# Optimization experiments

Measured on AMD Instinct MI355X. Metric: run time of the kernel, lower is better.

The kernel has to match this reference:

```python
import math
import jax
import jax.numpy as jnp
from jax import lax
import numpy as np


D_MODEL = 1024
BATCH = 4
SEQ = 8192
DEC_BATCH = 128
DEC_SEQ = 4
PAST_LEN = 16384

EPS = 1e-6
ROPE_THETA = 10000.0
N_MEM = 256
WINDOW = 128
A_HD = 64
A_HEADS = D_MODEL // 128
A_KV = A_HEADS // 4
A_GROUP = A_HEADS // A_KV
A_SCALE = A_HD ** -0.5
B_HEADS = D_MODEL // 256
B_DK = 128
B_DV = 128
CONV_W = 4
GDN_CHUNK = 64
B_CONV_CH = B_HEADS * (2 * B_DK + B_DV)
C_HEADS = 4
C_HD = 128
N_BRANCH = 3
BRANCH_W = A_HEADS * A_HD
D_FF = ((8 * D_MODEL + 3 * 256 - 1) // (3 * 256)) * 256


def _in_sizes():
    return [A_HEADS * A_HD, A_KV * A_HD, A_KV * A_HD,
            B_CONV_CH,
            B_HEADS, B_HEADS,
            B_HEADS * B_DV,
            C_HEADS * C_HD,
            N_BRANCH * D_MODEL]


def _split_points():
    return np.cumsum(_in_sizes())[:-1].tolist()


def _rms_norm(x, gain):
    xf = x.astype(jnp.float32)
    y = xf * lax.rsqrt(jnp.mean(xf * xf, axis=-1, keepdims=True) + EPS)
    return (y * gain.astype(jnp.float32)).astype(x.dtype)


def _l2norm(x):
    return x * lax.rsqrt(jnp.sum(x * x, axis=-1, keepdims=True) + EPS)


def _rope(x, pos):
    half = x.shape[-1] // 2
    inv = ROPE_THETA ** (-jnp.arange(half, dtype=jnp.float32) / half)
    ang = pos.astype(jnp.float32)[:, None] * inv[None, :]
    cos = jnp.cos(ang)[:, None, :]
    sin = jnp.sin(ang)[:, None, :]
    xf = x.astype(jnp.float32)
    x1, x2 = xf[..., :half], xf[..., half:]
    return jnp.concatenate([x1 * cos - x2 * sin, x2 * cos + x1 * sin], axis=-1).astype(x.dtype)


def _window_mask(qpos, kpos):
    d = qpos - kpos
    return (d >= 0) & (d < WINDOW) & (kpos >= 0)


def _sink_softmax(logits, sink):
    s = jnp.broadcast_to(sink.astype(jnp.float32).reshape(A_KV, A_GROUP, 1, 1), logits.shape[:-1] + (1,))
    p = jax.nn.softmax(jnp.concatenate([logits, s], axis=-1), axis=-1)
    return p[..., :-1]


def _swa_prompt(q, k, v, sink):
    Bsz, L = q.shape[:2]
    nb = L // WINDOW
    qb = q.reshape(Bsz, nb, WINDOW, A_KV, A_GROUP, A_HD)
    kb = k.reshape(Bsz, nb, WINDOW, A_KV, A_HD)
    vb = v.reshape(Bsz, nb, WINDOW, A_KV, A_HD)

    def with_prev(t):
        prev = jnp.concatenate([jnp.zeros_like(t[:, :1]), t[:, :-1]], axis=1)
        return jnp.concatenate([prev, t], axis=2)

    kk, vv = with_prev(kb), with_prev(vb)
    logits = jnp.einsum('bnqkgd,bnskd->bnkgqs', qb, kk, preferred_element_type=jnp.float32) * A_SCALE
    blk = jnp.arange(nb, dtype=jnp.int32)[:, None] * WINDOW
    qpos = blk + jnp.arange(WINDOW, dtype=jnp.int32)[None, :]
    kpos = blk - WINDOW + jnp.arange(2 * WINDOW, dtype=jnp.int32)[None, :]
    mask = _window_mask(qpos[:, :, None], kpos[:, None, :])
    logits = jnp.where(mask[None, :, None, None], logits, -jnp.inf)
    p = _sink_softmax(logits, sink)
    o = jnp.einsum('bnkgqs,bnskd->bnqkgd', p.astype(vv.dtype), vv)
    return o.reshape(Bsz, L, A_HEADS * A_HD)


def _swa_decode(q, k, v, win_k, win_v, sink, pos):
    Bsz, L = q.shape[:2]
    kk = jnp.concatenate([win_k.astype(k.dtype), k], axis=1)
    vv = jnp.concatenate([win_v.astype(v.dtype), v], axis=1)
    qg = q.reshape(Bsz, L, A_KV, A_GROUP, A_HD)
    logits = jnp.einsum('bqkgd,bskd->bkgqs', qg, kk, preferred_element_type=jnp.float32) * A_SCALE
    kpos = jnp.concatenate([pos[0] - WINDOW + jnp.arange(WINDOW, dtype=jnp.int32), pos])
    mask = _window_mask(pos[:, None], kpos[None, :])
    logits = jnp.where(mask, logits, -jnp.inf)
    p = _sink_softmax(logits, sink)
    o = jnp.einsum('bkgqs,bskd->bqkgd', p.astype(vv.dtype), vv)
    return o.reshape(Bsz, L, A_HEADS * A_HD), kk[:, -WINDOW:], vv[:, -WINDOW:]


def _gated_delta_rule(q, k, v, g, beta, state):
    Bsz, L, H, DK = q.shape
    DV = v.shape[-1]
    C = min(GDN_CHUNK, L)
    pad = (-L) % C
    N = (L + pad) // C

    def chunks(t):
        t = jnp.pad(t, [(0, 0), (0, pad)] + [(0, 0)] * (t.ndim - 2))
        t = t.reshape((Bsz, N, C) + t.shape[2:])
        return jnp.moveaxis(jnp.moveaxis(t, 1, 0), 3, 2)

    qc, kc, vc, gc, bc = chunks(q), chunks(k), chunks(v), chunks(g), chunks(beta)
    gcum = jnp.cumsum(gc, axis=-1)
    tri = jnp.tril(jnp.ones((C, C), dtype=bool))
    strict = jnp.tril(jnp.ones((C, C), dtype=bool), -1)
    decay = jnp.exp(jnp.where(tri, gcum[..., :, None] - gcum[..., None, :], -jnp.inf))
    kb = kc * bc[..., None]
    a = jnp.where(strict, jnp.einsum('nbhid,nbhjd->nbhij', kb, kc) * decay, 0.0)
    eye = jnp.eye(C, dtype=jnp.float32)
    rhs = jnp.concatenate([vc * bc[..., None], kb * jnp.exp(gcum)[..., None]], axis=-1)
    sol = lax.linalg.triangular_solve(a + eye, rhs, left_side=True, lower=True, unit_diagonal=True)
    u, w = sol[..., :DV], sol[..., DV:]
    qk = jnp.einsum('nbhid,nbhjd->nbhij', qc, kc) * decay

    def step(S, inp):
        q_i, k_i, u_i, w_i, qk_i, g_i = inp
        v_new = u_i - jnp.einsum('bhck,bhkv->bhcv', w_i, S)
        o_i = (jnp.einsum('bhck,bhkv->bhcv', q_i * jnp.exp(g_i)[..., None], S)
               + jnp.einsum('bhij,bhjv->bhiv', qk_i, v_new))
        g_last = g_i[..., -1]
        S = (S * jnp.exp(g_last)[..., None, None]
             + jnp.einsum('bhck,bhcv->bhkv', k_i * jnp.exp(g_last[..., None] - g_i)[..., None], v_new))
        return S, o_i

    S, o = lax.scan(step, state, (qc, kc, u, w, qk, gcum))
    o = jnp.swapaxes(jnp.moveaxis(o, 0, 1), 2, 3).reshape(Bsz, N * C, H, DV)[:, :L]
    return o, S


def _gdn_branch(qkv_raw, b_raw, a_raw, z, conv_hist, rec_state, conv_w, a_log, dt_bias, norm_w):
    Bsz, L, _ = qkv_raw.shape
    xx = jnp.concatenate([conv_hist.astype(qkv_raw.dtype), qkv_raw], axis=1)
    conv = sum(xx[:, i:i + L] * conv_w[i].astype(qkv_raw.dtype) for i in range(CONV_W))
    qkv = jax.nn.silu(conv).astype(jnp.float32)
    q, k, v = jnp.split(qkv, [B_HEADS * B_DK, 2 * B_HEADS * B_DK], axis=-1)
    q = _l2norm(q.reshape(Bsz, L, B_HEADS, B_DK)) * (B_DK ** -0.5)
    k = _l2norm(k.reshape(Bsz, L, B_HEADS, B_DK))
    v = v.reshape(Bsz, L, B_HEADS, B_DV)
    beta = jax.nn.sigmoid(b_raw.astype(jnp.float32))
    g = -jnp.exp(a_log.astype(jnp.float32)) * jax.nn.softplus(a_raw.astype(jnp.float32) + dt_bias.astype(jnp.float32))
    o, S = _gated_delta_rule(q, k, v, g, beta, rec_state.astype(jnp.float32))
    o = _rms_norm(o, norm_w) * jax.nn.silu(z.astype(jnp.float32).reshape(Bsz, L, B_HEADS, B_DV))
    return o.reshape(Bsz, L, B_HEADS * B_DV).astype(qkv_raw.dtype), xx[:, -(CONV_W - 1):], S


def _mem_kv(mem, ln_mem, w_mem_kv):
    Bsz, M, _ = mem.shape
    k, v = jnp.split(_rms_norm(mem, ln_mem) @ w_mem_kv, 2, axis=-1)
    return k.reshape(Bsz, M, C_HEADS, C_HD), v.reshape(Bsz, M, C_HEADS, C_HD)


def _mem_attend(q, mk, mv):
    logits = jnp.einsum('bqhd,bshd->bhqs', q, mk.astype(q.dtype), preferred_element_type=jnp.float32) * (C_HD ** -0.5)
    p = jax.nn.softmax(logits, axis=-1)
    o = jnp.einsum('bhqs,bshd->bqhd', p.astype(q.dtype), mv.astype(q.dtype))
    return o.reshape(q.shape[0], q.shape[1], C_HEADS * C_HD)


def _layer(x, pos, swa_fn, conv_hist, rec_state, mem_k, mem_v, p):
    Bsz, L, _ = x.shape
    h = _rms_norm(x, p['ln_mix_pre'])
    qa, ka, va, qkvb, bb, ab, zb, qc, gates = jnp.split(h @ p['w_in'], _split_points(), axis=-1)
    qa = _rope(qa.reshape(Bsz, L, A_HEADS, A_HD), pos)
    ka = _rope(ka.reshape(Bsz, L, A_KV, A_HD), pos)
    va = va.reshape(Bsz, L, A_KV, A_HD)
    oa, new_wk, new_wv = swa_fn(qa, ka, va)
    ob, new_conv, new_rec = _gdn_branch(qkvb, bb, ab, zb, conv_hist, rec_state, p['gdn_conv_w'],
                                        p['gdn_a_log'], p['gdn_dt_bias'], p['gdn_norm_w'])
    oc = _mem_attend(qc.reshape(Bsz, L, C_HEADS, C_HD), mem_k, mem_v)
    branches = jnp.stack([oa.astype(x.dtype), ob.astype(x.dtype), oc.astype(x.dtype)], axis=2)
    up = jnp.einsum('blnc,ncd->blnd', branches, p['w_branch'])
    gate = jax.nn.sigmoid(gates.reshape(Bsz, L, N_BRANCH, D_MODEL))
    mix = jnp.sum(gate * up, axis=2) @ p['w_out']
    x = x + _rms_norm(mix, p['ln_mix_post'])
    h = _rms_norm(x, p['ln_ffn_pre'])
    gt, uf = jnp.split(h @ p['w_ffn_in'], 2, axis=-1)
    f = (jax.nn.silu(gt) * uf) @ p['w_ffn_out']
    x = x + _rms_norm(f, p['ln_ffn_post'])
    return x, new_wk, new_wv, new_conv, new_rec


def setup_inputs(seed: int = 0) -> dict:
    key = jax.random.key(seed)
    ks = jax.random.split(key, 26)
    f32 = jnp.float32

    def nrm(k, shape, scale):
        return jax.random.normal(k, shape, f32) * scale

    def gain(k, n):
        return 1.0 + 0.05 * jax.random.normal(k, (n,), f32)

    n_in = int(sum(_in_sizes()))
    dt = jnp.exp(jax.random.uniform(ks[13], (B_HEADS,), f32, math.log(1e-3), math.log(1e-1)))
    return {
        'x_prompt': nrm(ks[0], (BATCH, SEQ, D_MODEL), 1.0),
        'x_sample': nrm(ks[1], (DEC_BATCH, DEC_SEQ, D_MODEL), 1.0),
        'mem_prompt': nrm(ks[2], (BATCH, N_MEM, D_MODEL), 1.0),
        'state_win_k': nrm(ks[3], (DEC_BATCH, WINDOW, A_KV, A_HD), 1.0),
        'state_win_v': nrm(ks[4], (DEC_BATCH, WINDOW, A_KV, A_HD), 1.0),
        'state_conv': nrm(ks[5], (DEC_BATCH, CONV_W - 1, B_CONV_CH), 1.0),
        'state_rec': nrm(ks[6], (DEC_BATCH, B_HEADS, B_DK, B_DV), 0.5),
        'cache_mem_k': nrm(ks[7], (DEC_BATCH, N_MEM, C_HEADS, C_HD), 1.0),
        'cache_mem_v': nrm(ks[8], (DEC_BATCH, N_MEM, C_HEADS, C_HD), 1.0),
        'ln_mix_pre': gain(ks[9], D_MODEL),
        'w_in': nrm(ks[10], (D_MODEL, n_in), D_MODEL ** -0.5),
        'attn_sink': nrm(ks[11], (A_HEADS,), 0.5),
        'gdn_conv_w': nrm(ks[12], (CONV_W, B_CONV_CH), CONV_W ** -0.5),
        'gdn_a_log': jnp.log(jax.random.uniform(ks[14], (B_HEADS,), f32, 1.0, 16.0)),
        'gdn_dt_bias': dt + jnp.log(-jnp.expm1(-dt)),
        'gdn_norm_w': gain(ks[15], B_DV),
        'ln_mem': gain(ks[16], D_MODEL),
        'w_mem_kv': nrm(ks[17], (D_MODEL, 2 * C_HEADS * C_HD), D_MODEL ** -0.5),
        'w_branch': nrm(ks[18], (N_BRANCH, BRANCH_W, D_MODEL), BRANCH_W ** -0.5),
        'w_out': nrm(ks[19], (D_MODEL, D_MODEL), D_MODEL ** -0.5),
        'ln_mix_post': gain(ks[20], D_MODEL),
        'ln_ffn_pre': gain(ks[21], D_MODEL),
        'w_ffn_in': nrm(ks[22], (D_MODEL, 2 * D_FF), D_MODEL ** -0.5),
        'w_ffn_out': nrm(ks[23], (D_FF, D_MODEL), D_FF ** -0.5),
        'ln_ffn_post': gain(ks[24], D_MODEL),
    }

# ... rest of the reference not shown
```

## Files before the change

### kernel.hip

```cpp
#include <hip/hip_runtime.h>
#include <hip/hip_cooperative_groups.h>
#include <cstdio>
#include <cstdint>
namespace cg = cooperative_groups;

typedef unsigned short u16;
using bf16x8 = __attribute__((ext_vector_type(8))) short;
using bf16x4 = __attribute__((ext_vector_type(4))) short;
using f32x4 = __attribute__((ext_vector_type(4))) float;
#define DEV __device__ __forceinline__

#define REP_MASK 0
#ifndef N_LAUNCH_MODE
#define N_LAUNCH_MODE 1
#endif

constexpr int TP = 32768, TSMP = 512, TT = 33280, DM = 1024;
constexpr int SEQ = 8192;
constexpr int NP1 = 3328;
constexpr int C_QA = 0, C_KA = 512, C_VA = 640, C_QKVB = 768, C_ZB = 2304, C_QC = 2816;
constexpr int NGATE = 3072;
constexpr int DFF = 2816;
constexpr int WIN_LD = 6408;
constexpr float EPS = 1e-6f;
// ... 73 lines not shown
  s += __builtin_bit_cast(float, __builtin_amdgcn_update_dpp(0, __builtin_bit_cast(int, s), 0x4E, 0xf, 0xf, true));
  s += __builtin_bit_cast(float, __builtin_amdgcn_update_dpp(0, __builtin_bit_cast(int, s), 0x124, 0xf, 0xf, true));
  s += __builtin_bit_cast(float, __builtin_amdgcn_update_dpp(0, __builtin_bit_cast(int, s), 0x128, 0xf, 0xf, true));
  return s;
}
DEV float bflo(unsigned w) { return __uint_as_float(w << 16); }
DEV float bfhi(unsigned w) { return __uint_as_float(w & 0xffff0000u); }
DEV void unpack8(uint4 v, float* o) {
  o[0] = bflo(v.x); o[1] = bfhi(v.x); o[2] = bflo(v.y); o[3] = bfhi(v.y);
  o[4] = bflo(v.z); o[5] = bfhi(v.z); o[6] = bflo(v.w); o[7] = bfhi(v.w);
}
DEV uint4 pack8(const float* o) {
  uint4 v; v.x = pack2(o[0], o[1]); v.y = pack2(o[2], o[3]); v.z = pack2(o[4], o[5]); v.w = pack2(o[6], o[7]);
  return v;
}
DEV float sigmoidf_(float x) { return __builtin_amdgcn_rcpf(1.f + __expf(-x)); }
DEV float siluf_(float x) { return x * __builtin_amdgcn_rcpf(1.f + __expf(-x)); }
DEV float wave_sum(float v) {
#pragma unroll
  for (int o = 32; o > 0; o >>= 1) v += __shfl_xor(v, o);
  return v;
}
DEV bf16x8 mk8(bf16x4 lo, bf16x4 hi) { return __builtin_shufflevector(lo, hi, 0, 1, 2, 3, 4, 5, 6, 7); }
DEV bf16x8 pack_acc2(f32x4 a, f32x4 b) {
  union { unsigned u[4]; bf16x8 v; } x;
  x.u[0] = pack2(a[0], a[1]); x.u[1] = pack2(a[2], a[3]); x.u[2] = pack2(b[0], b[1]); x.u[3] = pack2(b[2], b[3]);
  return x.v;
}
#define MFMA16(a, b, c) __builtin_amdgcn_mfma_f32_16x16x32_bf16((a), (b), (c), 0, 0, 0)

constexpr int G_BK = 64, G_HALF = 128, G_HT = G_HALF * G_BK;
DEV int lds_byte(int r, int c) {
  int st = (r >> 4) * 2 + (c >> 5), rr = r & 15, cc = c & 31, ob = rr * 64 + cc * 2;
  return st * 1024 + (ob ^ (((ob >> 9) & 1) << 5));
}
DEV void stage_rc(int b, int& R, int& C) {
  int st = b / 1024, sb = b % 1024, swz = sb ^ (((sb >> 9) & 1) << 5);
  R = (st >> 1) * 16 + swz / 64;
  C = (st & 1) * 32 + (swz % 64) / 2;
}

#define LAS __attribute__((address_space(3)))
struct GNext { const u16* A; const u16* B; int brow, bcol, valid; };
template <class Epi>
DEV void gemm_tile(const u16* __restrict__ A, int lda, const u16* __restrict__ Bt, int ldb, int K, int brow, int bcol, bool pre_issued, GNext nx, Epi epi) {
  LAS unsigned char* lds = (LAS unsigned char*)smem;
  constexpr int HTB = G_HT * 2;
  const int tid = threadIdx.x, wid = __builtin_amdgcn_readfirstlane(tid >> 6), lane = tid & 63, wr = wid >> 2, wc = wid & 3, fr = lane & 15, fq = lane >> 4;
  unsigned voffA[2], voffB[2];
#pragma unroll
  for (int i = 0; i < 2; ++i) {
    int R, C;
    stage_rc(tid * 16 + i * 8192, R, C);
    voffA[i] = (unsigned)(R * lda + C) * 2u;
    voffB[i] = (unsigned)(R * ldb + C) * 2u;
  }
  const size_t kstep = (size_t)(G_BK * 2);
  const size_t hstepA = (size_t)G_HALF * lda * 2, hstepB = (size_t)G_HALF * ldb * 2;
  const unsigned ldsw = (unsigned)wid * 1024u;
  const int aoff = lds_byte(wr * 64 + fr, fq * 8), boff = lds_byte(wc * 32 + fr, fq * 8);
  const char* cA = (const char*)A + (size_t)brow * lda * 2;
  const char* cB = (const char*)Bt + (size_t)bcol * ldb * 2;
#define SA(b, h) (((b)*2 + (h)) * HTB)
#define SB(b, h) ((4 + (b)*2 + (h)) * HTB)
#define STAGE(bufoff, gbase, voff)                                                                                      \
  do {                                                                                                                  \
    _Pragma("unroll") for (int _i = 0; _i < 2; ++_i) __builtin_amdgcn_global_load_lds(                                  \
        (const unsigned*)((const char*)(gbase) + (voff)[_i]), (LAS unsigned*)(lds + (bufoff) + ldsw + _i * 8192), 16, 0, 0); \
  } while (0)
#define LDA(dst, b, h)                                                                                                  \
  do {                                                                                                                  \
    _Pragma("unroll") for (int m = 0; m < 4; ++m) _Pragma("unroll") for (int k = 0; k < 2; ++k) dst[m][k] =             \
        *(const LAS bf16x8*)(lds + SA(b, h) + aoff + m * 2048 + k * 1024);                                              \
  } while (0)
#define LDB(dst, b, h)                                                                                                  \
  do {                                                                                                                  \
    _Pragma("unroll") for (int n = 0; n < 2; ++n) _Pragma("unroll") for (int k = 0; k < 2; ++k) dst[n][k] =             \
        *(const LAS bf16x8*)(lds + SB(b, h) + boff + n * 2048 + k * 1024);                                              \
  } while (0)
#define MMA(ai, bj, At_, Bt_)                                                                                           \
  do {                                                                                                                  \
    __builtin_amdgcn_s_setprio(1);                                                                                      \
    _Pragma("unroll") for (int m = 0; m < 4; ++m) _Pragma("unroll") for (int n = 0; n < 2; ++n)                         \
        _Pragma("unroll") for (int k = 0; k < 2; ++k) acc[ai][bj][m][n] = MFMA16(Bt_[n][k], At_[m][k], acc[ai][bj][m][n]); \
    __builtin_amdgcn_s_setprio(0);                                                                                      \
  } while (0)
#define WAIT_V(n) asm volatile("s_waitcnt vmcnt(" #n ")" ::: "memory")
#define WAIT_L(n) asm volatile("s_waitcnt lgkmcnt(" #n ")" ::: "memory")
#define BAR __builtin_amdgcn_s_barrier()
#define SCHED __builtin_amdgcn_sched_barrier(0)
  f32x4 acc[2][2][4][2];
#pragma unroll
  for (int a = 0; a < 2; ++a)
#pragma unroll
    for (int b = 0; b < 2; ++b)
#pragma unroll
      for (int m = 0; m < 4; ++m)
#pragma unroll
        for (int n = 0; n < 2; ++n) acc[a][b][m][n] = (f32x4){0.f, 0.f, 0.f, 0.f};
  bf16x8 At[4][2], B0[2][2], B1[2][2];
  const int nt = K / G_BK;
  if (!pre_issued) {
    WAIT_V(0);
    __syncthreads();
    STAGE(SB(0, 0), cB, voffB); STAGE(SA(0, 0), cA, voffA); STAGE(SB(0, 1), cB + hstepB, voffB); STAGE(SA(0, 1), cA + hstepA, voffA);
  }
  if (wr == 1) BAR;
  WAIT_V(4); BAR;
  STAGE(SB(1, 0), cB + kstep, voffB); STAGE(SA(1, 0), cA + kstep, voffA); STAGE(SB(1, 1), cB + hstepB + kstep, voffB);
  WAIT_V(6); BAR;
#pragma unroll 1
  for (int t = 0; t < nt - 2; t += 2) {
    const char* a1 = cA + (size_t)(t + 1) * kstep;
    const char* a2 = cA + (size_t)(t + 2) * kstep; const char* b2 = cB + (size_t)(t + 2) * kstep;
    const char* a3 = a2 + kstep; const char* b3 = b2 + kstep;
    LDB(B0, 0, 0); SCHED; LDA(At, 0, 0); STAGE(SA(1, 1), a1 + hstepA, voffA);
    WAIT_L(8); BAR; WAIT_L(0); MMA(0, 0, At, B0); BAR; SCHED;
    LDB(B1, 0, 1); STAGE(SB(0, 0), b2, voffB);
    BAR; WAIT_L(0); MMA(0, 1, At, B1); BAR;
    LDA(At, 0, 1); STAGE(SA(0, 0), a2, voffA);
    BAR; WAIT_L(0); MMA(1, 0, At, B0); BAR; SCHED;
    STAGE(SB(0, 1), b2 + hstepB, voffB);
    WAIT_V(6); BAR; MMA(1, 1, At, B1); BAR;
    LDB(B0, 1, 0); SCHED; LDA(At, 1, 0); STAGE(SA(0, 1), a2 + hstepA, voffA);
    WAIT_L(8); BAR; WAIT_L(0); MMA(0, 0, At, B0); BAR; SCHED;
    LDB(B1, 1, 1); STAGE(SB(1, 0), b3, voffB);
    BAR; WAIT_L(0); MMA(0, 1, At, B1); BAR;
    LDA(At, 1, 1); STAGE(SA(1, 0), a3, voffA);
    BAR; WAIT_L(0); MMA(1, 0, At, B0); BAR; SCHED;
    STAGE(SB(1, 1), b3 + hstepB, voffB);
    WAIT_V(6); BAR; MMA(1, 1, At, B1); BAR;
  }
  { const char* a1 = cA + (size_t)(nt - 1) * kstep;
    LDB(B0, 0, 0); LDA(At, 0, 0); STAGE(SA(1, 1), a1 + hstepA, voffA);
    BAR; WAIT_L(0); MMA(0, 0, At, B0); BAR;
    LDB(B1, 0, 1); BAR; WAIT_L(0); MMA(0, 1, At, B1); BAR;
    LDA(At, 0, 1); WAIT_V(4); BAR; WAIT_L(0); MMA(1, 0, At, B0); MMA(1, 1, At, B1); BAR; }
  { LDB(B0, 1, 0); LDA(At, 1, 0); WAIT_V(2); BAR; WAIT_L(0); MMA(0, 0, At, B0); BAR;
    LDB(B1, 1, 1); WAIT_V(0); BAR; WAIT_L(0); MMA(0, 1, At, B1); BAR;
    LDA(At, 1, 1); BAR; WAIT_L(0); MMA(1, 0, At, B0); MMA(1, 1, At, B1); BAR; }
  if (wr == 0) BAR;
  if (nx.valid) {
    const char* nA = (const char*)nx.A + (size_t)nx.brow * lda * 2;
    const char* nB = (const char*)nx.B + (size_t)nx.bcol * ldb * 2;
    STAGE(SB(0, 0), nB, voffB); STAGE(SA(0, 0), nA, voffA); STAGE(SB(0, 1), nB + hstepB, voffB); STAGE(SA(0, 1), nA + hstepA, voffA);
  }
  epi(acc, brow + wr * 64 + fr, bcol + wc * 32 + fq * 4);
#undef SA
#undef SB
#undef STAGE
#undef LDA
#undef LDB
#undef MMA
}
#define EPI_LOOP(ai, bj, m, n) \
  _Pragma("unroll") for (int ai = 0; ai < 2; ++ai) _Pragma("unroll") for (int bj = 0; bj < 2; ++bj) \
  _Pragma("unroll") for (int m = 0; m < 4; ++m) _Pragma("unroll") for (int n = 0; n < 2; ++n)

typedef f32x4 (&AccRef)[2][2][4][2];

DEV void tile_map(int t, int nM, int nN, int& pm, int& pn) {
  const int NX = 8, WGM = 8;
  int nwg = nM * nN;
  int q = nwg / NX, r = nwg % NX, xcd = t % NX, off = t / NX;
  int wgid = (xcd < r ? xcd * (q + 1) : r * (q + 1) + (xcd - r) * q) + off;
  int nig = WGM * nN, gid = wgid / nig, fm = gid * WGM, gsz = min(nM - fm, WGM);
  pm = fm + ((wgid % nig) % gsz);
  pn = (wgid % nig) / gsz;
}

DEV void store_bf4(u16* dst, f32x4 v) {
  uint2 w; w.x = pack2(v[0], v[1]); w.y = pack2(v[2], v[3]);
  *(uint2*)dst = w;
}

DEV void transpose_tile(const float* __restrict__ src, int ld, int k0, int c0, u16* __restrict__ dst, int lddst, int drow0) {
  float* t = (float*)smem;
  int tid = threadIdx.x, lx = tid & 63, ly = tid >> 6;
#pragma unroll
  for (int i = 0; i < 8; ++i) { int r = ly + 8 * i; t[r * 65 + lx] = src[(size_t)(k0 + r) * ld + c0 + lx]; }
  __syncthreads();
  {
    const int j = tid >> 3, ks = tid & 7;
    float v[8];
#pragma unroll
    for (int e = 0; e < 8; ++e) v[e] = t[(ks * 8 + e) * 65 + j];
    *(uint4*)&dst[(size_t)(drow0 + j) * lddst + k0 + ks * 8] = pack8(v);
  }
  __syncthreads();
}

DEV void phase_prep(const Params& p) {
  char* ws = p.ws;
  const int G = gridDim.x;
  for (int ti = blockIdx.x; ti < 4608; ti += G) {
    if (ti < 1600) {
      int kt = ti / 100, ct = ti % 100;
      int c0 = ct * 64 < 2304 ? ct * 64 : ct * 64 + 8;
      transpose_tile(p.w_in, WIN_LD, kt * 64, c0, (u16*)(ws + WS_WIN), 1024, ct * 64);
    } else if (ti < 1856) {
      int t2 = ti - 1600, kt = t2 / 16, ct = t2 % 16;
      transpose_tile(p.w_mem_kv, 1024, kt * 64, ct * 64, (u16*)(ws + WS_WMEM), 1024, ct * 64);
    } else if (ti < 2240) {
      int t2 = ti - 1856, n = t2 / 128, r = t2 % 128, kt = r / 16, ct = r % 16;
      transpose_tile(p.w_branch + (size_t)n * 512 * 1024, 1024, kt * 64, ct * 64, (u16*)(ws + WS_WBR) + (size_t)n * 1024 * 512, 512, ct * 64);
    } else if (ti < 2496) {
      int t2 = ti - 2240, kt = t2 / 16, ct = t2 % 16;
      transpose_tile(p.w_out, 1024, kt * 64, ct * 64, (u16*)(ws + WS_WOUT), 1024, ct * 64);
    } else if (ti < 3904) {
      int t2 = ti - 2496, kt = t2 / 88, ct = t2 % 88;
      int c0 = ct * 64, drow;
      if (c0 < DFF) drow = (c0 / 128) * 256 + (c0 % 128);
      else { int c1 = c0 - DFF; drow = (c1 / 128) * 256 + 128 + (c1 % 128); }
      transpose_tile(p.w_ffn_in, 2 * DFF, kt * 64, c0, (u16*)(ws + WS_WF1), 1024, drow);
    } else {
      int t2 = ti - 3904, kt = t2 / 16, ct = t2 % 16;
      transpose_tile(p.w_ffn_out, 1024, kt * 64, ct * 64, (u16*)(ws + WS_WF2), DFF, ct * 64);
    }
  }
  if (blockIdx.x == 0 && threadIdx.x < 16) ((unsigned*)(ws + WS_CTR))[threadIdx.x] = 0u;
  {
    float2* rope = (float2*)(ws + WS_ROPE);
    for (int idx = blockIdx.x * 512 + threadIdx.x; idx < 8196 * 32; idx += G * 512) {
      int pi = idx >> 5, i = idx & 31;
      int pos = pi < 8192 ? pi : 16384 + (pi - 8192);
      float ang = (float)pos * ROPE_INV[i];
      double rev = (double)ang * 0.15915494309189535;
      float fr = (float)(rev - floor(rev));
      rope[idx] = make_float2(__builtin_amdgcn_cosf(fr), __builtin_amdgcn_sinf(fr));
    }
  }
  {
    float* wba = (float*)smem;
    __syncthreads();
    for (int i = threadIdx.x; i < 1024 * 8; i += 512) wba[i] = p.w_in[(size_t)(i >> 3) * WIN_LD + 2304 + (i & 7)];
    __syncthreads();
    int wid = threadIdx.x >> 6, lane = threadIdx.x & 63;
    for (int it = blockIdx.x; it < (TT + 1024) / 8; it += G) {
      int r = it * 8 + wid;
      const float* src; const float* gain; u16* dst;
      if (r < TP) { src = p.x_prompt + (size_t)r * DM; gain = p.ln_mix_pre; dst = (u16*)(ws + WS_H) + (size_t)r * DM; }
      else if (r < TT) { src = p.x_sample + (size_t)(r - TP) * DM; gain = p.ln_mix_pre; dst = (u16*)(ws + WS_H) + (size_t)r * DM; }
      else { src = p.mem_prompt + (size_t)(r - TT) * DM; gain = p.ln_mem; dst = (u16*)(ws + WS_HMEM) + (size_t)(r - TT) * DM; }
      float4 v[4];
      float ss = 0.f;
#pragma unroll
      for (int i = 0; i < 4; ++i) {
        v[i] = ((const float4*)src)[lane + 64 * i];
        ss += v[i].x * v[i].x + v[i].y * v[i].y + v[i].z * v[i].z + v[i].w * v[i].w;
      }
      ss = wave_sum(ss);
      float rstd = rsqrtf(ss * (1.f / DM) + EPS);
      float d8[8] = {0, 0, 0, 0, 0, 0, 0, 0};
#pragma unroll
      for (int i = 0; i < 4; ++i) {
        float4 g = ((const float4*)gain)[lane + 64 * i];
        float h0 = v[i].x * rstd * g.x, h1 = v[i].y * rstd * g.y, h2 = v[i].z * rstd * g.z, h3 = v[i].w * rstd * g.w;
        uint2 w; w.x = pack2(h0, h1); w.y = pack2(h2, h3);
        ((uint2*)dst)[lane + 64 * i] = w;
        if (r < TT) {
          int k = (lane + 64 * i) * 4;
          float hh[4] = {h0, h1, h2, h3};
#pragma unroll
          for (int e = 0; e < 4; ++e) {
            float4 wa = *(const float4*)&wba[(k + e) * 8], wb = *(const float4*)&wba[(k + e) * 8 + 4];
            d8[0] += hh[e] * wa.x; d8[1] += hh[e] * wa.y; d8[2] += hh[e] * wa.z; d8[3] += hh[e] * wa.w;
            d8[4] += hh[e] * wb.x; d8[5] += hh[e] * wb.y; d8[6] += hh[e] * wb.z; d8[7] += hh[e] * wb.w;
          }
        }
      }
      if (r < TT) {
#pragma unroll
        for (int c = 0; c < 8; ++c) d8[c] = wave_sum(d8[c]);
        if (lane == 0) {
          float* ba = (float*)(ws + WS_BA) + (size_t)r * 8;
          *(float4*)ba = make_float4(d8[0], d8[1], d8[2], d8[3]);
          *(float4*)(ba + 4) = make_float4(d8[4], d8[5], d8[6], d8[7]);
        }
      }
    }
    __syncthreads();
  }
}

DEV void gemm_p1_phase(const Params& p) {
  char* ws = p.ws;
  const int G = gridDim.x;
  bool pre = false;
  for (int t = blockIdx.x; t < 1706; t += G) {
    const int tn = t + G;
    GNext nx{nullptr, nullptr, 0, 0, 0};
    if (tn < 1706) {
      if (tn < 1690) { int pm, pn; tile_map(tn, 130, 13, pm, pn); nx = GNext{(const u16*)(ws + WS_H), (const u16*)(ws + WS_WIN), pm * 256, pn * 256, 1}; }
      else { int t2 = tn - 1690; nx = GNext{(const u16*)(ws + WS_HMEM), (const u16*)(ws + WS_WMEM), (t2 >> 2) * 256, (t2 & 3) * 256, 1}; }
    }
    if (t < 1690) {
      int pm, pn; tile_map(t, 130, 13, pm, pn);
      u16* P1 = (u16*)(ws + WS_P1);
      gemm_tile((const u16*)(ws + WS_H), 1024, (const u16*)(ws + WS_WIN), 1024, 1024, pm * 256, pn * 256, pre, nx,
                [&](AccRef acc, int r0, int c0) {
                  EPI_LOOP(ai, bj, m, n) {
                    int row = r0 + ai * 128 + m * 16, col = c0 + bj * 128 + n * 16;
                    store_bf4(P1 + (size_t)row * NP1 + col, acc[ai][bj][m][n]);
                  }
                });
    } else {
      int t2 = t - 1690, pm = t2 >> 2, pn = t2 & 3;
      u16* MK = (u16*)(ws + WS_MEMKV);
      float* out = p.out;
      gemm_tile((const u16*)(ws + WS_HMEM), 1024, (const u16*)(ws + WS_WMEM), 1024, 1024, pm * 256, pn * 256, pre, nx,
                [&](AccRef acc, int r0, int c0) {
                  EPI_LOOP(ai, bj, m, n) {
                    int row = r0 + ai * 128 + m * 16, col = c0 + bj * 128 + n * 16;
                    f32x4 v = acc[ai][bj][m][n];
                    store_bf4(MK + (size_t)row * 1024 + col, v);
                    float* o = col < 512 ? out + OFF_MKP + (size_t)row * 512 + col : out + OFF_MVP + (size_t)row * 512 + (col - 512);
                    *(float4*)o = make_float4(v[0], v[1], v[2], v[3]);
                  }
                });
    }
    pre = nx.valid;
  }
}

DEV int kperm(int k) { return (k & ~31) | (((k >> 2) & 3) << 3) | (((k >> 4) & 1) << 2) | (k & 3); }
DEV float softplusf_(float x) { return x > 20.f ? x : log1pf(__expf(x)); }

DEV void gdn_pre_item(const Params& p, int item) {
  char* ws = p.ws;
  const u16* P1 = (const u16*)(ws + WS_P1);
  int n = item & 127, bh = item >> 7, h = bh & 3, b = bh >> 2;
  int tid = threadIdx.x, lane = tid & 63, wid = tid >> 6, fr = lane & 15, fq = lane >> 4;
  float* qf = (float*)smem;
  float* kf = qf + 8192;
  float* vf = kf + 8192;
  u16* kb = (u16*)(vf + 8192);
  u16* qb = kb + 64 * 136;
  float* Am = (float*)(qb + 64 * 136);
  float* s_g = Am + 64 * 68;
  float* s_beta = s_g + 64;
  float* s_gc = s_beta + 64;
  float* s_rq = s_gc + 64;
  float* s_rk = s_rq + 64;
  float* s_fw = s_rk + 64;
  u16* gs = (u16*)(ws + WS_GS) + (size_t)item * GS_ITEM;
  u16* g_w = gs, *g_qe = gs + 8192, *g_kdT = gs + 16384, *g_uT = gs + 24576, *g_qk = gs + 32768;
  const size_t tokbase = (size_t)b * SEQ + (size_t)n * 64;

  if (tid < 384) {
    int cgp = tid % 48, tg = tid / 48, part = cgp >> 4, d0 = (cgp & 15) * 8;
    int ch = part * 512 + h * 128 + d0;
    uint4 rawp[11];
#pragma unroll
    for (int r = 0; r < 11; ++r) {
      int l = n * 64 + tg * 8 - 3 + r;
      rawp[r] = make_uint4(0, 0, 0, 0);
      if (l >= 0) rawp[r] = *(const uint4*)(P1 + ((size_t)b * SEQ + l) * NP1 + C_QKVB + ch);
    }
    float* dstb = part == 0 ? qf : (part == 1 ? kf : vf);
#pragma unroll
    for (int eh = 0; eh < 2; ++eh) {
      float cw[4][4];
#pragma unroll
      for (int j = 0; j < 4; ++j) {
        float4 a = *(const float4*)(p.gdn_conv_w + j * 1536 + ch + eh * 4);
        cw[j][0] = a.x; cw[j][1] = a.y; cw[j][2] = a.z; cw[j][3] = a.w;
// ... 853 lines not shown
      x1[i][0] = xv.x + mv[i][0] * rstd * g.x; x1[i][1] = xv.y + mv[i][1] * rstd * g.y;
      x1[i][2] = xv.z + mv[i][2] * rstd * g.z; x1[i][3] = xv.w + mv[i][3] * rstd * g.w;
      s2 += x1[i][0] * x1[i][0] + x1[i][1] * x1[i][1] + x1[i][2] * x1[i][2] + x1[i][3] * x1[i][3];
      ((float4*)(p.out + (size_t)r * DM))[lane + 64 * i] = make_float4(x1[i][0], x1[i][1], x1[i][2], x1[i][3]);
    }
    s2 = wave_sum(s2);
    float r2 = rsqrtf(s2 * (1.f / DM) + EPS);
    u16* hd = (u16*)(ws + WS_H) + (size_t)r * DM;
#pragma unroll
    for (int i = 0; i < 4; ++i) {
      float4 g = ((const float4*)p.ln_ffn_pre)[lane + 64 * i];
      uint2 w; w.x = pack2(x1[i][0] * r2 * g.x, x1[i][1] * r2 * g.y); w.y = pack2(x1[i][2] * r2 * g.z, x1[i][3] * r2 * g.w);
      ((uint2*)hd)[lane + 64 * i] = w;
    }
  }
}
DEV void rowpass2(const Params& p) {
  char* ws = p.ws;
  int wid = threadIdx.x >> 6, lane = threadIdx.x & 63;
  for (int it = blockIdx.x; it < TT / 8; it += gridDim.x) {
    int r = it * 8 + wid;
    const u16* fx = (const u16*)(ws + WS_F2) + (size_t)r * DM;
    float mv[4][4];
    float ss = 0.f;
#pragma unroll
    for (int i = 0; i < 4; ++i) {
      if (r < TP) {
        uint2 w = ((const uint2*)fx)[lane + 64 * i];
        mv[i][0] = bflo(w.x); mv[i][1] = bfhi(w.x); mv[i][2] = bflo(w.y); mv[i][3] = bfhi(w.y);
      } else {
        float4 w = make_float4(0.f, 0.f, 0.f, 0.f);
#pragma unroll
        for (int ks = 0; ks < 11; ++ks) {
          float4 q = ((const float4*)((const float*)(ws + WS_ACC9) + ((size_t)ks * TSMP + (r - TP)) * DM))[lane + 64 * i];
          w.x += q.x; w.y += q.y; w.z += q.z; w.w += q.w;
        }
        mv[i][0] = w.x; mv[i][1] = w.y; mv[i][2] = w.z; mv[i][3] = w.w;
      }
      ss += mv[i][0] * mv[i][0] + mv[i][1] * mv[i][1] + mv[i][2] * mv[i][2] + mv[i][3] * mv[i][3];
    }
    ss = wave_sum(ss);
    float rstd = rsqrtf(ss * (1.f / DM) + EPS);
    float4* yo = (float4*)(p.out + (size_t)r * DM);
#pragma unroll
    for (int i = 0; i < 4; ++i) {
      float4 xv = yo[lane + 64 * i];
      float4 g = ((const float4*)p.ln_ffn_post)[lane + 64 * i];
      xv.x += mv[i][0] * rstd * g.x; xv.y += mv[i][1] * rstd * g.y; xv.z += mv[i][2] * rstd * g.z; xv.w += mv[i][3] * rstd * g.w;
      yo[lane + 64 * i] = xv;
    }
  }
}

constexpr size_t GX_OFF = (size_t)TT * 1536 * 2;
DEV u16* gate_ptr(char* ws, char* p_out_base, int row, int c) {
  if (row >= TP) return (u16*)(ws + WS_GSMP) + (size_t)(row - TP) * NGATE + c;
  u16* base = (u16*)(ws + WS_P1) + (size_t)row * NP1;
  if (c < 1536) return base + 768 + c;
  if (c < 2304) return base + (c - 1536);
  if (c < 2816) return base + 2816 + (c - 2304);
  return (u16*)(p_out_base + GX_OFF) + (size_t)row * 256 + (c - 2816);
}
DEV void gate_tile(const Params& p, int pm, int pn, bool pre, GNext nx) {
  char* ws = p.ws;
  gemm_tile((const u16*)(ws + WS_H), 1024, (const u16*)(ws + WS_WIN) + (size_t)NP1 * 1024, 1024, 1024, pm * 256, pn * 256, pre, nx,
            [&](AccRef acc, int r0, int c0) {
              EPI_LOOP(ai, bj, m, n) {
                int row = r0 + ai * 128 + m * 16, col = c0 + bj * 128 + n * 16;
                f32x4 v = acc[ai][bj][m][n];
                f32x4 sg = {sigmoidf_(v[0]), sigmoidf_(v[1]), sigmoidf_(v[2]), sigmoidf_(v[3])};
                store_bf4(gate_ptr(ws, (char*)p.out, row, col), sg);
              }
            });
}

DEV void gate_item(const Params& p, int it) {
  int pm, pn;
  if (it < 768) tile_map(it, 128, 6, pm, pn);
  else { int s2 = it - 768; pm = 128 + s2 / 12; pn = s2 % 12; }
  GNext nx;
  nx.A = nullptr; nx.B = nullptr; nx.brow = 0; nx.bcol = 0; nx.valid = 0;
  gate_tile(p, pm, pn, false, nx);
}

DEV void gate_item2(const Params& p, int it) {
  int pm, pn; tile_map(it, 128, 6, pm, pn);
  GNext nx;
  nx.A = nullptr; nx.B = nullptr; nx.brow = 0; nx.bcol = 0; nx.valid = 0;
  gate_tile(p, pm, pn + 6, false, nx);
}

constexpr int NSCAN = 32;
__global__ void __launch_bounds__(512) fwd_megakernel(Params p) {
  char* ws = p.ws;
  const int G = gridDim.x, bid = blockIdx.x;
  const int lo = (int)p.ph_lo, hi = (int)p.ph_hi;
#ifndef ONLY_PH
#define ONLY_PH -1
#endif
#ifndef REP_MASK
#define REP_MASK 0
#endif
#define PH(k) if ((ONLY_PH < 0 || ONLY_PH == (k)) && lo <= (k) && (k) < hi) for (int rep_ = 0; rep_ <= (((REP_MASK) >> (k)) & 1); ++rep_)
#define SYNC(k) if (lo <= (k) && (k) + 1 < hi) { cg::this_grid().sync(); }
  PH(0) phase_prep(p);
  SYNC(0)
  PH(1) gemm_p1_phase(p);
  SYNC(1)
  PH(2) for (int it = bid; it < 2048; it += G) gdn_pre_item(p, it);
  SYNC(2)
  PH(3) {
#ifndef ONLY_SUB
#define ONLY_SUB -1
#endif
#ifndef SUB_MASK
#define SUB_MASK 63
#endif
#define SUB(k) (((SUB_MASK) >> (k)) & 1)
#ifndef REP_SUB
#define REP_SUB 0
#endif
#ifndef REP_SCAN
#define REP_SCAN 0
#endif
    if (bid < NSCAN) gdn_scan<0>(p, bid);
    {
      unsigned* ctr = (unsigned*)(ws + WS_CTR);
      volatile int* slot = (volatile int*)(smem + LDS_BYTES - 16);
#define QUEUE_LOOP(k_, n_, body_)                                        \
  for (;;) {                                                             \
    __syncthreads();                                                     \
    if (threadIdx.x == 0) *slot = (int)atomicAdd(ctr + (k_), 1u);        \
    __syncthreads();                                                     \
    const int it = *slot;                                                \
    if (it >= (n_)) break;                                               \
    body_;                                                               \
  }
      QUEUE_LOOP(0, 792, gate_item(p, it))
      QUEUE_LOOP(1, 512, { attn_item<true>(p, it); if (threadIdx.x == 0) atomicAdd(ctr + 9, 1u); })
      QUEUE_LOOP(2, 512, { attn_item<false>(p, it); if (threadIdx.x == 0) atomicAdd(ctr + 9, 1u); })
      QUEUE_LOOP(3, 128, swa_decode_item(p, it))
      QUEUE_LOOP(4, 512, mem_decode_item(p, it))
      QUEUE_LOOP(5, 512, gdn_decode_item(p, it))
      if (threadIdx.x == 0) { while (__hip_atomic_load(ctr + 9, __ATOMIC_RELAXED, __HIP_MEMORY_SCOPE_AGENT) < 1024u) __builtin_amdgcn_s_sleep(8); }
      __syncthreads();
      QUEUE_LOOP(7, 768, gate_item2(p, it))
#undef QUEUE_LOOP
    }
  }
  SYNC(3)
#ifdef PROBE_SCAN_MODE
  PH(3) { if (bid < NSCAN) gdn_scan<PROBE_SCAN_MODE>(p, bid); }
  SYNC(3)
#endif
  PH(4) gdn_finalize(p);
  SYNC(4)
  PH(5) {
    u16* stash = (u16*)(ws + WS_STASH);
    const u16* BR = (const u16*)p.out;
    bool pre = false;
    for (int t = bid; t < 520; t += G) {
      int pm, pn; tile_map(t, 130, 4, pm, pn);
#pragma unroll 1
      for (int nbr = 0; nbr < 3; ++nbr) {
        GNext nx{nullptr, nullptr, pm * 256, pn * 256, 0};
        if (nbr < 2) { nx.A = BR + (nbr + 1) * 512; nx.B = (const u16*)(ws + WS_WBR) + (size_t)(nbr + 1) * 1024 * 512; nx.valid = 1; }
        else if (t + G < 520) { int qm, qn; tile_map(t + G, 130, 4, qm, qn); nx.A = BR; nx.B = (const u16*)(ws + WS_WBR); nx.brow = qm * 256; nx.bcol = qn * 256; nx.valid = 1; }
        const bool pre_now = pre; pre = nx.valid;
        gemm_tile(BR + nbr * 512, 1536, (const u16*)(ws + WS_WBR) + (size_t)nbr * 1024 * 512, 512, 512, pm * 256, pn * 256, pre_now, nx,
                  [&](AccRef acc, int r0, int c0) {
                    EPI_LOOP(ai, bj, m, n) {
                      int row = r0 + ai * 128 + m * 16, col = c0 + bj * 128 + n * 16;
                      f32x4 v = acc[ai][bj][m][n];
                      uint2 gw = *(const uint2*)gate_ptr(ws, (char*)p.out, row, nbr * 1024 + col);
                      f32x4 r = {v[0] * bflo(gw.x), v[1] * bfhi(gw.x), v[2] * bflo(gw.y), v[3] * bfhi(gw.y)};
                      u16* sp = stash + (size_t)row * DM + col;
                      if (nbr > 0) {
                        uint2 sw = *(const uint2*)sp;
                        r[0] += bflo(sw.x); r[1] += bfhi(sw.x); r[2] += bflo(sw.y); r[3] += bfhi(sw.y);
                      }
                      store_bf4(sp, r);
                    }
                  });
      }
    }
  }
  SYNC(5)
  PH(6) {
    u16* mix = (u16*)(ws + WS_MIX);
    float* acc6 = (float*)(ws + WS_ACC6);
    bool pre = false;
    for (int t = bid; t < 544; t += G) {
      if (t < 512) {
        int pm, pn; tile_map(t, 128, 4, pm, pn);
        GNext nx{(const u16*)(ws + WS_STASH), (const u16*)(ws + WS_WOUT), 0, 0, 0};
        if (t + G < 512) { int qm, qn; tile_map(t + G, 128, 4, qm, qn); nx.brow = qm * 256; nx.bcol = qn * 256; nx.valid = 1; }
        const bool pre_now = pre; pre = nx.valid;
        gemm_tile((const u16*)(ws + WS_STASH), 1024, (const u16*)(ws + WS_WOUT), 1024, 1024, pm * 256, pn * 256, pre_now, nx,
                  [&](AccRef acc, int r0, int c0) {
                    EPI_LOOP(ai, bj, m, n) {
                      int row = r0 + ai * 128 + m * 16, col = c0 + bj * 128 + n * 16;
                      store_bf4(mix + (size_t)row * DM + col, acc[ai][bj][m][n]);
                    }
                  });
      } else {
        const int s2 = t - 512, tl = s2 >> 2, ks = s2 & 3, pm = 128 + (tl >> 2), pn = tl & 3;
        gemm_tile((const u16*)(ws + WS_STASH) + ks * 256, 1024, (const u16*)(ws + WS_WOUT) + ks * 256, 1024, 256, pm * 256, pn * 256, false,
                  GNext{nullptr, nullptr, 0, 0, 0},
                  [&](AccRef acc, int r0, int c0) {
                    EPI_LOOP(ai, bj, m, n) {
                      int row = r0 + ai * 128 + m * 16 - TP, col = c0 + bj * 128 + n * 16;
                      float* d = acc6 + ((size_t)ks * TSMP + row) * DM + col;
                      f32x4 v = acc[ai][bj][m][n];
                      *(float4*)d = make_float4(v[0], v[1], v[2], v[3]);
                    }
                  });
        pre = false;
      }
    }
  }
  SYNC(6)
  PH(7) rowpass1(p);
  SYNC(7)
  PH(8) {
    u16* F1 = (u16*)(ws + WS_P1);
    bool pre = false;
    for (int t = bid; t < 2860; t += G) {
      int pm, pn; tile_map(t, 130, 22, pm, pn);
      GNext nx{(const u16*)(ws + WS_H), (const u16*)(ws + WS_WF1), 0, 0, 0};
      if (t + G < 2860) { int qm, qn; tile_map(t + G, 130, 22, qm, qn); nx.brow = qm * 256; nx.bcol = qn * 256; nx.valid = 1; }
      const bool pre_now = pre; pre = nx.valid;
      gemm_tile((const u16*)(ws + WS_H), 1024, (const u16*)(ws + WS_WF1), 1024, 1024, pm * 256, pn * 256, pre_now, nx,
                [&](AccRef acc, int r0, int c0) {
                  int cbase = pn * 128 + (c0 - pn * 256);
                  _Pragma("unroll") for (int ai = 0; ai < 2; ++ai) _Pragma("unroll") for (int m = 0; m < 4; ++m) _Pragma("unroll") for (int n = 0; n < 2; ++n) {
                    int row = r0 + ai * 128 + m * 16, col = cbase + n * 16;
                    f32x4 g = acc[ai][0][m][n], u = acc[ai][1][m][n];
                    f32x4 r = {siluf_(g[0]) * u[0], siluf_(g[1]) * u[1], siluf_(g[2]) * u[2], siluf_(g[3]) * u[3]};
                    store_bf4(F1 + (size_t)row * DFF + col, r);
                  }
                });
    }
  }
  SYNC(8)
  PH(9) {
    u16* F2 = (u16*)(ws + WS_F2);
    float* acc9 = (float*)(ws + WS_ACC9);
    bool pre = false;
    for (int t = bid; t < 600; t += G) {
      if (t < 512) {
        int pm, pn; tile_map(t, 128, 4, pm, pn);
        GNext nx{(const u16*)(ws + WS_P1), (const u16*)(ws + WS_WF2), 0, 0, 0};
        if (t + G < 512) { int qm, qn; tile_map(t + G, 128, 4, qm, qn); nx.brow = qm * 256; nx.bcol = qn * 256; nx.valid = 1; }
        const bool pre_now = pre; pre = nx.valid;
        gemm_tile((const u16*)(ws + WS_P1), DFF, (const u16*)(ws + WS_WF2), DFF, DFF, pm * 256, pn * 256, pre_now, nx,
                  [&](AccRef acc, int r0, int c0) {
                    EPI_LOOP(ai, bj, m, n) {
                      int row = r0 + ai * 128 + m * 16, col = c0 + bj * 128 + n * 16;
                      store_bf4(F2 + (size_t)row * DM + col, acc[ai][bj][m][n]);
                    }
                  });
      } else {
        const int s2 = t - 512, tl = s2 / 11, ks = s2 % 11, pm = 128 + (tl >> 2), pn = tl & 3;
        gemm_tile((const u16*)(ws + WS_P1) + ks * 256, DFF, (const u16*)(ws + WS_WF2) + ks * 256, DFF, 256, pm * 256, pn * 256, false,
                  GNext{nullptr, nullptr, 0, 0, 0},
                  [&](AccRef acc, int r0, int c0) {
                    EPI_LOOP(ai, bj, m, n) {
                      int row = r0 + ai * 128 + m * 16 - TP, col = c0 + bj * 128 + n * 16;
                      float* d = acc9 + ((size_t)ks * TSMP + row) * DM + col;
                      f32x4 v = acc[ai][bj][m][n];
                      *(float4*)d = make_float4(v[0], v[1], v[2], v[3]);
                    }
                  });
        pre = false;
      }
    }
  }
  SYNC(9)
  PH(10) rowpass2(p);
}

extern "C" void kernel_launch(void* const* d_in, const int* in_sizes, int n_in, void* d_out, int out_size, void* d_ws,
                              size_t ws_size, hipStream_t stream) {
  static int grid_blocks = 0;
  if (grid_blocks == 0) {
    if (n_in != 25 || (size_t)out_size != OUT_TOTAL || ws_size < WS_END) {
      fprintf(stderr, "kernel_launch: unexpected sizes n_in=%d out=%d ws=%zu (need %zu)\n", n_in, out_size, ws_size, (size_t)WS_END);
      grid_blocks = -1;
      return;
    }
    int dev = 0, cus = 0, per_cu = 0;
    hipGetDevice(&dev);
    hipDeviceGetAttribute(&cus, hipDeviceAttributeMultiprocessorCount, dev);
    hipFuncSetAttribute((const void*)fwd_megakernel, hipFuncAttributeMaxDynamicSharedMemorySize, LDS_BYTES);
    hipOccupancyMaxActiveBlocksPerMultiprocessor(&per_cu, (const void*)fwd_megakernel, 512, LDS_BYTES);
    if (per_cu < 1) { fprintf(stderr, "kernel_launch: occupancy query says 0 blocks per CU\n"); grid_blocks = -1; return; }
    grid_blocks = cus * 1;
  }
  if (grid_blocks < 0) return;
  Params p{};
  const float** pp = (const float**)&p;
  for (int i = 0; i < 25; ++i) pp[i] = (const float*)d_in[i];
  p.out = (float*)d_out;
  p.ws = (char*)d_ws;
#if N_LAUNCH_MODE == 1
#ifndef MAX_PH
#define MAX_PH 11
#endif
  p.ph_lo = 0; p.ph_hi = MAX_PH;
  void* args[] = {&p};
  hipError_t e = hipLaunchCooperativeKernel((const void*)fwd_megakernel, dim3(grid_blocks), dim3(512), args, LDS_BYTES, stream);
  if (e != hipSuccess) fprintf(stderr, "cooperative launch failed: %s (grid %d)\n", hipGetErrorString(e), grid_blocks);
#else
  for (int ph = 0; ph < 11; ++ph) {
    p.ph_lo = ph; p.ph_hi = ph + 1;
    hipLaunchKernelGGL(fwd_megakernel, dim3(grid_blocks), dim3(512), LDS_BYTES, stream, p);
  }
#endif
}
```

Before: 2.438 ms.

## Permute GEMM B-tile rows for 8-wide stores; move second gate GEMM to finalize phase

Remaps the staging row order of the B operand so each lane's accumulator holds adjacent output columns, and changes every epilogue's column indexing from n*16/fq*4 to n*4/fq*8 so stores cover contiguous spans. The second half of the gate GEMM no longer sits in the queue behind an atomic counter wait on the attention items. It now runs as a pipelined loop with next-tile prefetch in the gdn_finalize phase. Gate outputs that went to a scratch area in the output buffer now go into the P1 workspace. These changes are meant to improve store coalescing and remove a spin-wait, at the risk of layout mismatches in the remaining readers of these buffers.

```diff
diff --git a/kernel.hip b/kernel.hip
--- a/kernel.hip
+++ b/kernel.hip
@@ -149,8 +149,9 @@
   for (int i = 0; i < 2; ++i) {
     int R, C;
     stage_rc(tid * 16 + i * 8192, R, C);
+    const int rho = R & 31, Rb = (R & ~31) + 8 * ((rho & 15) >> 2) + 4 * (rho >> 4) + (rho & 3);
     voffA[i] = (unsigned)(R * lda + C) * 2u;
-    voffB[i] = (unsigned)(R * ldb + C) * 2u;
+    voffB[i] = (unsigned)(Rb * ldb + C) * 2u;
   }
   const size_t kstep = (size_t)(G_BK * 2);
   const size_t hstepA = (size_t)G_HALF * lda * 2, hstepB = (size_t)G_HALF * ldb * 2;
@@ -242,7 +243,7 @@
     const char* nB = (const char*)nx.B + (size_t)nx.bcol * ldb * 2;
     STAGE(SB(0, 0), nB, voffB); STAGE(SA(0, 0), nA, voffA); STAGE(SB(0, 1), nB + hstepB, voffB); STAGE(SA(0, 1), nA + hstepA, voffA);
   }
-  epi(acc, brow + wr * 64 + fr, bcol + wc * 32 + fq * 4);
+  epi(acc, brow + wr * 64 + fr, bcol + wc * 32 + fq * 8);
 #undef SA
 #undef SB
 #undef STAGE
@@ -315,7 +316,7 @@
       transpose_tile(p.w_ffn_out, 1024, kt * 64, ct * 64, (u16*)(ws + WS_WF2), DFF, ct * 64);
     }
   }
-  if (blockIdx.x == 0 && threadIdx.x < 16) ((unsigned*)(ws + WS_CTR))[threadIdx.x] = 0u;
+  if (blockIdx.x == 0 && threadIdx.x < 8) ((unsigned*)(ws + WS_CTR))[threadIdx.x] = 0u;
   {
     float2* rope = (float2*)(ws + WS_ROPE);
     for (int idx = blockIdx.x * 512 + threadIdx.x; idx < 8196 * 32; idx += G * 512) {
@@ -397,7 +398,7 @@
       gemm_tile((const u16*)(ws + WS_H), 1024, (const u16*)(ws + WS_WIN), 1024, 1024, pm * 256, pn * 256, pre, nx,
                 [&](AccRef acc, int r0, int c0) {
                   EPI_LOOP(ai, bj, m, n) {
-                    int row = r0 + ai * 128 + m * 16, col = c0 + bj * 128 + n * 16;
+                    int row = r0 + ai * 128 + m * 16, col = c0 + bj * 128 + n * 4;
                     store_bf4(P1 + (size_t)row * NP1 + col, acc[ai][bj][m][n]);
                   }
                 });
@@ -408,7 +409,7 @@
       gemm_tile((const u16*)(ws + WS_HMEM), 1024, (const u16*)(ws + WS_WMEM), 1024, 1024, pm * 256, pn * 256, pre, nx,
                 [&](AccRef acc, int r0, int c0) {
                   EPI_LOOP(ai, bj, m, n) {
-                    int row = r0 + ai * 128 + m * 16, col = c0 + bj * 128 + n * 16;
+                    int row = r0 + ai * 128 + m * 16, col = c0 + bj * 128 + n * 4;
                     f32x4 v = acc[ai][bj][m][n];
                     store_bf4(MK + (size_t)row * 1024 + col, v);
                     float* o = col < 512 ? out + OFF_MKP + (size_t)row * 512 + col : out + OFF_MVP + (size_t)row * 512 + (col - 512);
@@ -1368,24 +1369,20 @@
   }
 }
 
-constexpr size_t GX_OFF = (size_t)TT * 1536 * 2;
-DEV u16* gate_ptr(char* ws, char* p_out_base, int row, int c) {
+DEV u16* gate_ptr(char* ws, int row, int c) {
   if (row >= TP) return (u16*)(ws + WS_GSMP) + (size_t)(row - TP) * NGATE + c;
   u16* base = (u16*)(ws + WS_P1) + (size_t)row * NP1;
-  if (c < 1536) return base + 768 + c;
-  if (c < 2304) return base + (c - 1536);
-  if (c < 2816) return base + 2816 + (c - 2304);
-  return (u16*)(p_out_base + GX_OFF) + (size_t)row * 256 + (c - 2816);
+  return base + (c < 1536 ? 768 + c : (c < 2304 ? c - 1536 : c));
 }
 DEV void gate_tile(const Params& p, int pm, int pn, bool pre, GNext nx) {
   char* ws = p.ws;
   gemm_tile((const u16*)(ws + WS_H), 1024, (const u16*)(ws + WS_WIN) + (size_t)NP1 * 1024, 1024, 1024, pm * 256, pn * 256, pre, nx,
             [&](AccRef acc, int r0, int c0) {
               EPI_LOOP(ai, bj, m, n) {
-                int row = r0 + ai * 128 + m * 16, col = c0 + bj * 128 + n * 16;
+                int row = r0 + ai * 128 + m * 16, col = c0 + bj * 128 + n * 4;
                 f32x4 v = acc[ai][bj][m][n];
                 f32x4 sg = {sigmoidf_(v[0]), sigmoidf_(v[1]), sigmoidf_(v[2]), sigmoidf_(v[3])};
-                store_bf4(gate_ptr(ws, (char*)p.out, row, col), sg);
+                store_bf4(gate_ptr(ws, row, col), sg);
               }
             });
 }
@@ -1397,13 +1394,6 @@
   GNext nx;
   nx.A = nullptr; nx.B = nullptr; nx.brow = 0; nx.bcol = 0; nx.valid = 0;
   gate_tile(p, pm, pn, false, nx);
-}
-
-DEV void gate_item2(const Params& p, int it) {
-  int pm, pn; tile_map(it, 128, 6, pm, pn);
-  GNext nx;
-  nx.A = nullptr; nx.B = nullptr; nx.brow = 0; nx.bcol = 0; nx.valid = 0;
-  gate_tile(p, pm, pn + 6, false, nx);
 }
 
 constexpr int NSCAN = 32;
@@ -1453,14 +1443,11 @@
     body_;                                                               \
   }
       QUEUE_LOOP(0, 792, gate_item(p, it))
-      QUEUE_LOOP(1, 512, { attn_item<true>(p, it); if (threadIdx.x == 0) atomicAdd(ctr + 9, 1u); })
-      QUEUE_LOOP(2, 512, { attn_item<false>(p, it); if (threadIdx.x == 0) atomicAdd(ctr + 9, 1u); })
+      QUEUE_LOOP(1, 512, attn_item<true>(p, it))
+      QUEUE_LOOP(2, 512, attn_item<false>(p, it))
       QUEUE_LOOP(3, 128, swa_decode_item(p, it))
       QUEUE_LOOP(4, 512, mem_decode_item(p, it))
       QUEUE_LOOP(5, 512, gdn_decode_item(p, it))
-      if (threadIdx.x == 0) { while (__hip_atomic_load(ctr + 9, __ATOMIC_RELAXED, __HIP_MEMORY_SCOPE_AGENT) < 1024u) __builtin_amdgcn_s_sleep(8); }
-      __syncthreads();
-      QUEUE_LOOP(7, 768, gate_item2(p, it))
 #undef QUEUE_LOOP
     }
   }
@@ -1469,7 +1456,17 @@
   PH(3) { if (bid < NSCAN) gdn_scan<PROBE_SCAN_MODE>(p, bid); }
   SYNC(3)
 #endif
-  PH(4) gdn_finalize(p);
+  PH(4) {
+    gdn_finalize(p);
+    bool pre = false;
+    for (int t = bid; t < 768; t += G) {
+      int pm, pn; tile_map(t, 128, 6, pm, pn);
+      GNext nx{(const u16*)(ws + WS_H), (const u16*)(ws + WS_WIN) + (size_t)NP1 * 1024, 0, 0, 0};
+      if (t + G < 768) { int qm, qn; tile_map(t + G, 128, 6, qm, qn); nx.brow = qm * 256; nx.bcol = (qn + 6) * 256; nx.valid = 1; }
+      const bool pre_now = pre; pre = nx.valid;
+      gate_tile(p, pm, pn + 6, pre_now, nx);
+    }
+  }
   SYNC(4)
   PH(5) {
     u16* stash = (u16*)(ws + WS_STASH);
@@ -1486,9 +1483,9 @@
         gemm_tile(BR + nbr * 512, 1536, (const u16*)(ws + WS_WBR) + (size_t)nbr * 1024 * 512, 512, 512, pm * 256, pn * 256, pre_now, nx,
                   [&](AccRef acc, int r0, int c0) {
                     EPI_LOOP(ai, bj, m, n) {
-                      int row = r0 + ai * 128 + m * 16, col = c0 + bj * 128 + n * 16;
+                      int row = r0 + ai * 128 + m * 16, col = c0 + bj * 128 + n * 4;
                       f32x4 v = acc[ai][bj][m][n];
-                      uint2 gw = *(const uint2*)gate_ptr(ws, (char*)p.out, row, nbr * 1024 + col);
+                      uint2 gw = *(const uint2*)gate_ptr(ws, row, nbr * 1024 + col);
                       f32x4 r = {v[0] * bflo(gw.x), v[1] * bfhi(gw.x), v[2] * bflo(gw.y), v[3] * bfhi(gw.y)};
                       u16* sp = stash + (size_t)row * DM + col;
                       if (nbr > 0) {
@@ -1515,7 +1512,7 @@
         gemm_tile((const u16*)(ws + WS_STASH), 1024, (const u16*)(ws + WS_WOUT), 1024, 1024, pm * 256, pn * 256, pre_now, nx,
                   [&](AccRef acc, int r0, int c0) {
                     EPI_LOOP(ai, bj, m, n) {
-                      int row = r0 + ai * 128 + m * 16, col = c0 + bj * 128 + n * 16;
+                      int row = r0 + ai * 128 + m * 16, col = c0 + bj * 128 + n * 4;
                       store_bf4(mix + (size_t)row * DM + col, acc[ai][bj][m][n]);
                     }
                   });
@@ -1525,7 +1522,7 @@
                   GNext{nullptr, nullptr, 0, 0, 0},
                   [&](AccRef acc, int r0, int c0) {
                     EPI_LOOP(ai, bj, m, n) {
-                      int row = r0 + ai * 128 + m * 16 - TP, col = c0 + bj * 128 + n * 16;
+                      int row = r0 + ai * 128 + m * 16 - TP, col = c0 + bj * 128 + n * 4;
                       float* d = acc6 + ((size_t)ks * TSMP + row) * DM + col;
                       f32x4 v = acc[ai][bj][m][n];
                       *(float4*)d = make_float4(v[0], v[1], v[2], v[3]);
@@ -1550,7 +1547,7 @@
                 [&](AccRef acc, int r0, int c0) {
                   int cbase = pn * 128 + (c0 - pn * 256);
                   _Pragma("unroll") for (int ai = 0; ai < 2; ++ai) _Pragma("unroll") for (int m = 0; m < 4; ++m) _Pragma("unroll") for (int n = 0; n < 2; ++n) {
-                    int row = r0 + ai * 128 + m * 16, col = cbase + n * 16;
+                    int row = r0 + ai * 128 + m * 16, col = cbase + n * 4;
                     f32x4 g = acc[ai][0][m][n], u = acc[ai][1][m][n];
                     f32x4 r = {siluf_(g[0]) * u[0], siluf_(g[1]) * u[1], siluf_(g[2]) * u[2], siluf_(g[3]) * u[3]};
                     store_bf4(F1 + (size_t)row * DFF + col, r);
@@ -1572,7 +1569,7 @@
         gemm_tile((const u16*)(ws + WS_P1), DFF, (const u16*)(ws + WS_WF2), DFF, DFF, pm * 256, pn * 256, pre_now, nx,
                   [&](AccRef acc, int r0, int c0) {
                     EPI_LOOP(ai, bj, m, n) {
-                      int row = r0 + ai * 128 + m * 16, col = c0 + bj * 128 + n * 16;
+                      int row = r0 + ai * 128 + m * 16, col = c0 + bj * 128 + n * 4;
                       store_bf4(F2 + (size_t)row * DM + col, acc[ai][bj][m][n]);
                     }
                   });
@@ -1582,7 +1579,7 @@
                   GNext{nullptr, nullptr, 0, 0, 0},
                   [&](AccRef acc, int r0, int c0) {
                     EPI_LOOP(ai, bj, m, n) {
-                      int row = r0 + ai * 128 + m * 16 - TP, col = c0 + bj * 128 + n * 16;
+                      int row = r0 + ai * 128 + m * 16 - TP, col = c0 + bj * 128 + n * 4;
                       float* d = acc9 + ((size_t)ks * TSMP + row) * DM + col;
                       f32x4 v = acc[ai][bj][m][n];
                       *(float4*)d = make_float4(v[0], v[1], v[2], v[3]);
```

Result: faster. 2.346 ms (-3.8%).
